# Kernel optimization log

Measured on AMD Instinct MI355X. Metric: run time of the kernel, lower is better.

The kernel has to match this reference:

```python
"""Hybrid bidirectional encoder block with parallel head groups (Hymba-style).

Each layer: RMSNorm -> ONE combined input projection whose columns are split between
  (A) a bidirectional gated linear attention group (GLA, chunked, low-rank data-dependent
      key-wise decay, separate decay parameters per direction, per-head RMS output norm)
  (B) a short gated convolution group  y = B * conv3(C * h)  (centred depthwise width-3)
Each group is multiplied by its own SiLU gate path (Mamba-block widening), the two group
outputs are concatenated over head groups and sent through ONE output projection, then a
plain residual add. A final RMSNorm closes the trunk.

Inputs:  x (BATCH, SEQ, D_MODEL) float32 plus per-layer parameters (leading DEPTH axis).
Output:  (BATCH, SEQ, D_MODEL)
"""
import jax, jax.numpy as jnp
from jax import lax
import numpy as np

D_MODEL = 1024
BATCH = 8
SEQ = 4096
DEPTH = 1

GLA_HEADS = 4
GLA_DK = 128
GLA_DV = 256
GLA_QK_W = GLA_HEADS * GLA_DK
GLA_V_W = GLA_HEADS * GLA_DV
GATE_RANK = 16
GATE_NORM = 16.0
CHUNK = 64
CONV_W = 1024
CONV_WIDTH = 3
MIX_W = GLA_V_W + CONV_W
SPLITS = [GLA_QK_W, GLA_QK_W, GLA_V_W, GLA_V_W, GATE_RANK, GATE_RANK,
          CONV_W, CONV_W, CONV_W, CONV_W]
IN_W = sum(SPLITS)
EPS = 1e-6


def rmsnorm(x, g):
    xf = x.astype(jnp.float32)
    y = xf * lax.rsqrt(jnp.mean(xf * xf, axis=-1, keepdims=True) + EPS)
    return (y * g.astype(jnp.float32)).astype(x.dtype)


def gla_direction(q, k, v, g, strict):
    """Chunked gated linear attention in one scan direction.
    q,k,g: (B,H,S,dk) float32, g = log decay (<=0); v: (B,H,S,dv).
    Output o_i = q_i^T S_i with S_i = sum_{j<=i (or j<i if strict)} diag(prod_{t=j+1..i} a_t) k_j v_j^T.
    """
    bsz, nh, s, dk = q.shape
    dv = v.shape[-1]
    n = s // CHUNK
    q = q.reshape(bsz, nh, n, CHUNK, dk)
    k = k.reshape(bsz, nh, n, CHUNK, dk)
    v = v.reshape(bsz, nh, n, CHUNK, dv)
    g = g.reshape(bsz, nh, n, CHUNK, dk)
    b = jnp.cumsum(g, axis=3)
    b_ref = b[:, :, :, CHUNK // 2:CHUNK // 2 + 1, :]
    att = jnp.einsum('bhncd,bhnjd->bhncj', q * jnp.exp(b - b_ref), k * jnp.exp(b_ref - b))
    mask = jnp.tril(jnp.ones((CHUNK, CHUNK), dtype=bool), k=-1 if strict else 0)
    att = jnp.where(mask, att, 0.0)
    o_intra = jnp.einsum('bhncj,bhnjv->bhncv', att, v)
    b_last = b[:, :, :, -1:, :]
    q_in = q * jnp.exp(b)
    k_out = k * jnp.exp(b_last - b)
    decay_chunk = jnp.exp(b_last[:, :, :, 0, :])
    xs = (jnp.moveaxis(q_in, 2, 0), jnp.moveaxis(k_out, 2, 0),
          jnp.moveaxis(v, 2, 0), jnp.moveaxis(decay_chunk, 2, 0))

    def step(state, inp):
        qc, kc, vc, dc = inp
        o = jnp.einsum('bhcd,bhdv->bhcv', qc, state)
        state = dc[..., None] * state + jnp.einsum('bhcd,bhcv->bhdv', kc, vc)
        return state, o

    s0 = jnp.zeros((bsz, nh, dk, dv), jnp.float32)
    _, o_inter = lax.scan(step, s0, xs)
    o = o_intra + jnp.moveaxis(o_inter, 0, 2)
    return o.reshape(bsz, nh, s, dv)


def to_heads(t, d):
    bsz, s, _ = t.shape
    return t.reshape(bsz, s, -1, d).transpose(0, 2, 1, 3)


def hybrid_mixer(h, w_in, w_gk_f, b_gk_f, w_gk_b, b_gk_b, gla_norm_g, conv_w, conv_b, w_out):
    bsz, s, _ = h.shape
    proj = jnp.einsum('bsd,de->bse', h, w_in)
    idx = np.cumsum(SPLITS)[:-1].tolist()
    (q, k, v, z_a, lr_f, lr_b, b_gate, c_gate, h_c, z_c) = jnp.split(proj, idx, axis=-1)
    f32 = jnp.float32
    q = to_heads(q.astype(f32), GLA_DK) * (GLA_DK ** -0.5)
    k = to_heads(k.astype(f32), GLA_DK)
    v = to_heads(v.astype(f32), GLA_DV)
    g_f = jax.nn.log_sigmoid(jnp.einsum('bsr,re->bse', lr_f.astype(f32), w_gk_f.astype(f32))
                             + b_gk_f.astype(f32)) / GATE_NORM
    g_b = jax.nn.log_sigmoid(jnp.einsum('bsr,re->bse', lr_b.astype(f32), w_gk_b.astype(f32))
                             + b_gk_b.astype(f32)) / GATE_NORM
    g_f = to_heads(g_f, GLA_DK)
    g_b = to_heads(g_b, GLA_DK)
    o_fwd = gla_direction(q, k, v, g_f, strict=False)
    flip = lambda t: jnp.flip(t, axis=2)
    o_bwd = flip(gla_direction(flip(q), flip(k), flip(v), flip(g_b), strict=True))
    o = o_fwd + o_bwd
    o = o * lax.rsqrt(jnp.mean(o * o, axis=-1, keepdims=True) + EPS) * gla_norm_g.astype(f32)
    y_a = o.transpose(0, 2, 1, 3).reshape(bsz, s, GLA_V_W)
    y_a = (y_a * jax.nn.silu(z_a.astype(f32))).astype(h.dtype)
    u = c_gate * h_c
    up = jnp.pad(u, ((0, 0), (1, 1), (0, 0)))
    conv = (conv_w[0] * up[:, :-2] + conv_w[1] * up[:, 1:-1] + conv_w[2] * up[:, 2:]) + conv_b
    y_c = b_gate * conv * jax.nn.silu(z_c)
    y = jnp.concatenate([y_a, y_c.astype(h.dtype)], axis=-1)
    return jnp.einsum('bse,ed->bsd', y, w_out)


def setup_inputs(seed: int = 0) -> dict:
    key = jax.random.key(seed)
    ks = jax.random.split(key, 14)
    nrm = lambda k_, shp, sc: jax.random.normal(k_, shp, jnp.float32) * sc
    return {
        "x": nrm(ks[0], (BATCH, SEQ, D_MODEL), 1.0),
        "norm_g": 1.0 + nrm(ks[1], (DEPTH, D_MODEL), 0.02),
        "w_in": nrm(ks[2], (DEPTH, D_MODEL, IN_W), D_MODEL ** -0.5),
        "w_gk_f": nrm(ks[3], (DEPTH, GATE_RANK, GLA_QK_W), GATE_RANK ** -0.5),
        "b_gk_f": nrm(ks[4], (DEPTH, GLA_QK_W), 0.1),
        "w_gk_b": nrm(ks[5], (DEPTH, GATE_RANK, GLA_QK_W), GATE_RANK ** -0.5),
        "b_gk_b": nrm(ks[6], (DEPTH, GLA_QK_W), 0.1),
        "gla_norm_g": 1.0 + nrm(ks[7], (DEPTH, GLA_DV), 0.02),
        "conv_w": nrm(ks[8], (DEPTH, CONV_WIDTH, CONV_W), CONV_WIDTH ** -0.5),
        "conv_b": nrm(ks[9], (DEPTH, CONV_W), 0.02),
        "w_out": nrm(ks[10], (DEPTH, MIX_W, D_MODEL), MIX_W ** -0.5),
        "final_g": 1.0 + nrm(ks[11], (D_MODEL,), 0.02),
    }


def reference(x, norm_g, w_in, w_gk_f, b_gk_f, w_gk_b, b_gk_b, gla_norm_g, conv_w, conv_b, w_out, final_g):
    for layer in range(DEPTH):
        h = rmsnorm(x, norm_g[layer])
        x = x + hybrid_mixer(h, w_in[layer], w_gk_f[layer], b_gk_f[layer], w_gk_b[layer],
                             b_gk_b[layer], gla_norm_g[layer], conv_w[layer], conv_b[layer],
                             w_out[layer])
    return rmsnorm(x, final_g)
```

## Files before the change

kernel.hip:

```cpp
#include <hip/hip_runtime.h>
#include <hip/hip_cooperative_groups.h>
#include <cstdio>
#include <cstdint>
namespace cg = cooperative_groups;
namespace pg8 {
#define PG8_LAS __attribute__((address_space(3)))
typedef unsigned short bf16_t;
typedef short bf16x8 __attribute__((ext_vector_type(8)));
typedef float f32x4 __attribute__((ext_vector_type(4)));
typedef unsigned u32x4 __attribute__((ext_vector_type(4)));
constexpr int BM = 256, BK = 64, HALF = 128, HTB = HALF * BK * 2  , STAGE_BYTES = 8 * HTB, NXCD = 8, WGM = 8;

__host__ __device__ __forceinline__ int lds_byte(int r, int c) { const int st = (r >> 4) * 2 + (c >> 5), rr = r & 15, cc = c & 31, ob = rr * 64 + cc * 2; return st * 1024 + (ob ^ (((ob >> 9) & 1) << 5)); }
__host__ __device__ __forceinline__ void stage_rc(int b, int& R, int& C) { const int st = b / 1024, sb = b % 1024, swz = sb ^ (((sb >> 9) & 1) << 5); R = (st >> 1) * 16 + swz / 64; C = (st & 1) * 32 + (swz % 64) / 2; }
__host__ __device__ __forceinline__ int perm32(int rho) { const int n = rho >> 4, i = rho & 15; return 8 * (i >> 2) + 4 * n + (i & 3); }

struct Unit { int pm, pn; };
struct Gemm { const bf16_t* A; const bf16_t* Bt; int M, N, K; };

struct StaticOrder {
    int nM, nN, nwg, G, c;
    __host__ __device__ void init(int M, int N, int G_, int c_) { nM = M / BM; nN = N / BM; nwg = nM * nN; G = G_; c = c_; }
    __host__ __device__ bool next(int i, Unit& u) const {
        const long L = (long)i * G + c; if (L >= nwg) return false;
// ... 140 lines not shown

constexpr int NB = 8, SEQ = 4096, DM = 1024, M = NB * SEQ;
constexpr int INW = 7200, NPAD = 7424, MIXW = 2048;
constexpr int CH = 64;
constexpr float EPS = 1e-6f;
constexpr int NPH = 6;
constexpr int LDS_BYTES = 158784;
constexpr int L_BARW = 158720;
constexpr size_t WS_BAR = 384 * 1024;
constexpr size_t MiB = (size_t)1 << 20;
constexpr size_t WS_SSQ = 0, WS_WOT = 1 * MiB, WS_LR = 5 * MiB, WS_EV = 9 * MiB, WS_WINT = 13 * MiB;
constexpr size_t WS_V = 32 * MiB, WS_ZA = 96 * MiB, WS_Y = 160 * MiB;
constexpr size_t WS_Q = 288 * MiB, WS_K = 320 * MiB, WS_U = 352 * MiB, WS_BZ = 416 * MiB;
constexpr size_t WS_OF = 288 * MiB, WS_OB = 352 * MiB, WS_END = 481 * MiB;

struct Ctx {
    const float *x, *norm_g, *w_in, *wgf, *bgf, *wgb, *bgb, *gng, *conv_w, *conv_b, *w_out, *final_g;
    float* out; float* ssq; unsigned* cnt; float* LR; float* EV;
    bf16_t *WOT, *WINT, *V, *ZA, *Y, *Q, *K, *U, *BZ, *OF, *OB, *XB, *QAF, *KAF, *QAB, *KAB;
};

typedef __bf16 bf16x2_t __attribute__((ext_vector_type(2)));
__device__ __forceinline__ unsigned pkbf(float lo, float hi) { const f32x2v v = {lo, hi}; const bf16x2_t b = __builtin_convertvector(v, bf16x2_t); return __builtin_bit_cast(unsigned, b); }
__device__ __forceinline__ float bflo(unsigned u) { return __uint_as_float(u << 16); }
__device__ __forceinline__ float bfhi(unsigned u) { return __uint_as_float(u & 0xffff0000u); }
__device__ __forceinline__ float silu_f(float z) { return z * __builtin_amdgcn_rcpf(1.0f + __builtin_amdgcn_exp2f(z * -1.4426950408889634f)); }
__device__ __forceinline__ float wave_sum(float v) {
#pragma unroll
    for (int o = 1; o < 64; o <<= 1) v += __shfl_xor(v, o);
    return v;
}

__device__ __forceinline__ int in_srccol(int nb) {
    const int pn = nb >> 3, wb = nb & 7;
    if (pn < 12) return nb * 32;
    if (pn < 20) { const int j = pn - 12; return wb < 4 ? 4128 + 128 * j + 32 * wb : 5152 + 128 * j + 32 * (wb - 4); }
    if (pn < 28) { const int j = pn - 20; return wb < 4 ? 3104 + 128 * j + 32 * wb : 6176 + 128 * j + 32 * (wb - 4); }
    return wb == 0 ? 3072 : -1;
}
__device__ __forceinline__ void p0_transpose_item(const float* W, int N, int K, bf16_t* WT, int k0, int srccol, int dstrow0, const float* gs, LAS float* scr, int lane) {
    float vv[32], gg[32];
    const int sc_ = srccol >= 0 ? srccol : 0;
#pragma unroll
    for (int i = 0; i < 32; ++i) { const int kk = 2 * i + (lane >> 5); vv[i] = W[(size_t)(k0 + kk) * N + sc_ + (lane & 31)]; gg[i] = gs ? gs[k0 + kk] : 1.0f; }
#pragma unroll
    for (int i = 0; i < 32; ++i) { const int kk = 2 * i + (lane >> 5); scr[kk * 33 + (lane & 31)] = srccol >= 0 ? vv[i] * gg[i] : 0.f; }
    asm volatile("s_waitcnt lgkmcnt(0)" ::: "memory");
    const int c = lane & 7;
#pragma unroll
    for (int j = 0; j < 4; ++j) { const int n = (lane >> 3) + 8 * j; const LAS float* s = scr + (8 * c) * 33 + n;
        u32x4 o; o.x = pkbf(s[0 * 33], s[1 * 33]); o.y = pkbf(s[2 * 33], s[3 * 33]); o.z = pkbf(s[4 * 33], s[5 * 33]); o.w = pkbf(s[6 * 33], s[7 * 33]);
        *(u32x4*)(WT + (size_t)(dstrow0 + n) * K + k0 + 8 * c) = o; }
    asm volatile("s_waitcnt lgkmcnt(0)" ::: "memory");
}
__device__ __forceinline__ void phase0(const Ctx& c, LAS unsigned char* lds) {
    const int tid = threadIdx.x, lane = tid & 63, w = tid >> 6;
    const int gw = blockIdx.x * 8 + w, NGW = gridDim.x * 8;
    LAS float* scr = (LAS float*)(lds + w * 16384);
    constexpr int I_IN = 16 * 232, I_OUT = 32 * 32;
    for (int it = gw; it < I_IN + I_OUT; it += NGW) {
        if (it < I_IN) { const int kb = it / 232, nb = it % 232; p0_transpose_item(c.w_in, INW, DM, c.WINT, 64 * kb, in_srccol(nb), 32 * nb, c.norm_g, scr, lane); }
        else { const int r = it - I_IN, kb = r / 32, nb = r % 32; p0_transpose_item(c.w_out, DM, MIXW, c.WOT, 64 * kb, 32 * nb, 32 * nb, nullptr, scr, lane); }
    }
    for (int i = blockIdx.x * 512 + tid; i < M; i += gridDim.x * 512) c.ssq[i] = 0.f;
    for (int i = blockIdx.x * 512 + tid; i < 256 * 64; i += gridDim.x * 512) c.cnt[i] = 0u;
    for (int m0 = gw * 8; m0 < M; m0 += NGW * 8) {
        f32x4 v[8][4];
#pragma unroll
        for (int rr = 0; rr < 8; ++rr) { const f32x4* xr = (const f32x4*)(c.x + (size_t)(m0 + rr) * DM) + lane;
#pragma unroll
            for (int j = 0; j < 4; ++j) v[rr][j] = __builtin_nontemporal_load(xr + 64 * j); }
#pragma unroll
        for (int rr = 0; rr < 8; ++rr) { float s = 0.f;
#pragma unroll
            for (int j = 0; j < 4; ++j) s += (v[rr][j].x * v[rr][j].x + v[rr][j].y * v[rr][j].y) + (v[rr][j].z * v[rr][j].z + v[rr][j].w * v[rr][j].w);
            const float rstd = 1.0f / sqrtf(wave_sum(s) * (1.0f / DM) + EPS);
            u32x2* o8 = (u32x2*)(c.XB + (size_t)(m0 + rr) * DM) + lane;
#pragma unroll
            for (int j = 0; j < 4; ++j) { u32x2 o; o.x = pkbf(v[rr][j].x * rstd, v[rr][j].y * rstd); o.y = pkbf(v[rr][j].z * rstd, v[rr][j].w * rstd); o8[64 * j] = o; } }
    }
}

struct EpiIn {
    static constexpr bool PERM = true, AFTER_DRAIN = false;
    unsigned char* ws;
    __device__ __forceinline__ void operator()(const f32x4 (&acc)[2][2][4][2], const pg8::Unit& u, int wr, int wc, int fr, int fq) const {
        bf16_t* const Q = (bf16_t*)(ws + WS_Q); bf16_t* const K = (bf16_t*)(ws + WS_K); bf16_t* const V = (bf16_t*)(ws + WS_V); bf16_t* const ZA = (bf16_t*)(ws + WS_ZA);
        bf16_t* const U = (bf16_t*)(ws + WS_U); bf16_t* const BZ = (bf16_t*)(ws + WS_BZ); float* const LR = (float*)(ws + WS_LR);
        const int pn = u.pn; const int row0 = u.pm * 256 + wr * 64 + fr; const int cl = wc * 32 + 8 * fq;
        if (pn >= 4 && pn < 8) {
            const int hh = pn - 4, cs = (wc & 1) * 32 + 8 * fq;
#pragma unroll
            for (int ai = 0; ai < 2; ++ai)
#pragma unroll
                for (int m = 0; m < 4; ++m) { const int row = row0 + ai * 128 + m * 16; const int bb = row >> 12, ss = row & 4095;
#pragma unroll
                    for (int bj = 0; bj < 2; ++bj) { const int dvs = 2 * bj + (wc >> 1); const f32x4 v0 = acc[ai][bj][m][0], v1 = acc[ai][bj][m][1];
                        u32x4 o; o.x = pkbf(v0[0], v0[1]); o.y = pkbf(v0[2], v0[3]); o.z = pkbf(v1[0], v1[1]); o.w = pkbf(v1[2], v1[3]);
                        __builtin_nontemporal_store(o, (u32x4*)(V + ((size_t)(((bb * 4 + hh) * 4 + dvs) * 4096 + ss)) * 64 + cs)); } }
        } else if (pn < 4) {
            bf16_t* base; int pitch, col; float sc = 1.0f;
            if (pn < 2) { base = Q; pitch = 512; col = pn * 256; sc = 0.08838834764831845f; }
            else { base = K; pitch = 512; col = (pn - 2) * 256; }
#pragma unroll
            for (int ai = 0; ai < 2; ++ai)
#pragma unroll
                for (int m = 0; m < 4; ++m) { bf16_t* rowp = base + (size_t)(row0 + ai * 128 + m * 16) * pitch + col + cl;
#pragma unroll
                    for (int bj = 0; bj < 2; ++bj) { const f32x4 v0 = acc[ai][bj][m][0] * sc, v1 = acc[ai][bj][m][1] * sc;
                        u32x4 o; o.x = pkbf(v0[0], v0[1]); o.y = pkbf(v0[2], v0[3]); o.z = pkbf(v1[0], v1[1]); o.w = pkbf(v1[2], v1[3]);
                        __builtin_nontemporal_store(o, (u32x4*)(rowp + bj * 128)); } }
        } else if (pn < 12) {
            const int col = (pn - 8) * 256;
#pragma unroll
            for (int ai = 0; ai < 2; ++ai)
#pragma unroll
                for (int m = 0; m < 4; ++m) { bf16_t* rowp = ZA + (size_t)(row0 + ai * 128 + m * 16) * 1024 + col + cl;
#pragma unroll
                    for (int bj = 0; bj < 2; ++bj) { const f32x4 v0 = acc[ai][bj][m][0], v1 = acc[ai][bj][m][1];
                        u32x4 o; o.x = pkbf(v0[0], v0[1]); o.y = pkbf(v0[2], v0[3]); o.z = pkbf(v1[0], v1[1]); o.w = pkbf(v1[2], v1[3]);
                        __builtin_nontemporal_store(o, (u32x4*)(rowp + bj * 128)); } }
        } else if (pn < 20) {
            const int col = (pn - 12) * 128;
#pragma unroll
            for (int ai = 0; ai < 2; ++ai)
#pragma unroll
                for (int m = 0; m < 4; ++m) { bf16_t* rowp = U + (size_t)(row0 + ai * 128 + m * 16) * 1024 + col + cl;
                    const f32x4 v0 = acc[ai][0][m][0] * acc[ai][1][m][0], v1 = acc[ai][0][m][1] * acc[ai][1][m][1];
                    u32x4 o; o.x = pkbf(v0[0], v0[1]); o.y = pkbf(v0[2], v0[3]); o.z = pkbf(v1[0], v1[1]); o.w = pkbf(v1[2], v1[3]);
                    __builtin_nontemporal_store(o, (u32x4*)rowp); }
        } else if (pn < 28) {
            const int col = (pn - 20) * 128;
#pragma unroll
            for (int ai = 0; ai < 2; ++ai)
#pragma unroll
                for (int m = 0; m < 4; ++m) { bf16_t* rowp = BZ + (size_t)(row0 + ai * 128 + m * 16) * 1024 + col + cl;
                    const f32x4 b0 = acc[ai][0][m][0], b1 = acc[ai][0][m][1], z0 = acc[ai][1][m][0], z1 = acc[ai][1][m][1];
                    u32x4 o; o.x = pkbf(b0[0] * silu_f(z0[0]), b0[1] * silu_f(z0[1])); o.y = pkbf(b0[2] * silu_f(z0[2]), b0[3] * silu_f(z0[3]));
                    o.z = pkbf(b1[0] * silu_f(z1[0]), b1[1] * silu_f(z1[1])); o.w = pkbf(b1[2] * silu_f(z1[2]), b1[3] * silu_f(z1[3]));
                    __builtin_nontemporal_store(o, (u32x4*)rowp); }
        } else {
            if (wc == 0) {
#pragma unroll
                for (int ai = 0; ai < 2; ++ai)
#pragma unroll
                    for (int m = 0; m < 4; ++m) { float* rowp = LR + (size_t)(row0 + ai * 128 + m * 16) * 32 + 8 * fq;
                        *(f32x4*)rowp = acc[ai][0][m][0]; *(f32x4*)(rowp + 4) = acc[ai][0][m][1]; }
            }
        }
    }
};

__device__ __forceinline__ float logsig16(float z) { const float zl = z * 1.4426950408889634f; return (fminf(zl, 0.f) - __builtin_amdgcn_logf(1.0f + __builtin_amdgcn_exp2f(-fabsf(zl)))) * 0.0625f; }
__device__ __forceinline__ void gla_pre_item(const Ctx& c, int item, int next_item, f32x4& lrv, const float (&wg0)[2][16], const float (&wg1)[2][16], const float (&bgv)[2][2], LAS unsigned char* lds) {
    const int h = item & 3, n = (item >> 2) & 63, b = item >> 8;
    const int tid = threadIdx.x, lane = tid & 63, w = __builtin_amdgcn_readfirstlane(tid >> 6);
    const size_t tb = (size_t)b * SEQ + (size_t)n * CH;
    LAS float* lrs = (LAS float*)lds;
    LAS float* tots = (LAS float*)(lds + 8192);
    LAS float* gref = (LAS float*)(lds + 16384);
    const int d = 2 * lane, col = h * 128 + d;
    *(LAS f32x4*)(lrs + tid * 4) = lrv;
    const int odd = lane & 1, colp = h * 128 + 2 * (lane & ~1);
    u32x2 qv[4], kv[4];
#pragma unroll
    for (int ip = 0; ip < 4; ++ip) { const size_t off = (tb + 8 * w + 2 * ip + odd) * 512 + colp; qv[ip] = *(const u32x2*)(c.Q + off); kv[ip] = *(const u32x2*)(c.K + off); }
    { const int ni = next_item >= 0 ? next_item : item; const int n2 = (ni >> 2) & 63, b2 = ni >> 8; lrv = *(const f32x4*)(c.LR + ((size_t)b2 * SEQ + (size_t)n2 * CH) * 32 + tid * 4); }
    __syncthreads();
    float g[2][8][2];
#pragma unroll
    for (int dir = 0; dir < 2; ++dir) {
#pragma unroll
        for (int i = 0; i < 8; ++i) { const LAS float* lr = lrs + (8 * w + i) * 32 + dir * 16; f32x2v z = {bgv[dir][0], bgv[dir][1]};
#pragma unroll
            for (int r4 = 0; r4 < 4; ++r4) { const f32x4 l = *(const LAS f32x4*)(lr + 4 * r4);
#pragma unroll
                for (int e = 0; e < 4; ++e) { const f32x2v wv = {wg0[dir][4 * r4 + e], wg1[dir][4 * r4 + e]}; const f32x2v lv = {l[e], l[e]}; z = __builtin_elementwise_fma(lv, wv, z); } }
            g[dir][i][0] = logsig16(z.x); g[dir][i][1] = logsig16(z.y); }
    }
#pragma unroll
    for (int dd = 0; dd < 2; ++dd) {
        float s = 0.f;
#pragma unroll
        for (int i = 0; i < 8; ++i) { s += g[0][i][dd]; g[0][i][dd] = s; }
        tots[(0 * 8 + w) * 128 + d + dd] = s;
        s = 0.f;
#pragma unroll
        for (int i = 7; i >= 0; --i) { s += g[1][i][dd]; g[1][i][dd] = s; }
        tots[(1 * 8 + w) * 128 + d + dd] = s;
    }
    if (w == 4) { gref[d] = g[0][0][0]; gref[d + 1] = g[0][0][1]; }
    if (w == 3) { gref[128 + d] = g[1][7][0]; gref[128 + d + 1] = g[1][7][1]; }
    __syncthreads();
    float pre[2][2], bref[2][2], ball[2][2];
#pragma unroll
    for (int dd = 0; dd < 2; ++dd) {
        float pf = 0.f, af = 0.f, rf = 0.f, pb = 0.f, ab = 0.f, rb = 0.f;
#pragma unroll
        for (int ww = 0; ww < 8; ++ww) { const float tf = tots[ww * 128 + d + dd], tbk = tots[(8 + ww) * 128 + d + dd];
            af += tf; ab += tbk; if (ww < w) pf += tf; if (ww > w) pb += tbk; if (ww < 4) rf += tf; if (ww > 3) rb += tbk; }
        pre[0][dd] = pf; pre[1][dd] = pb; ball[0][dd] = af; ball[1][dd] = ab;
        bref[0][dd] = rf + gref[d + dd]; bref[1][dd] = rb + gref[128 + d + dd];
    }
    if (w == 0) {
#pragma unroll
        for (int dir = 0; dir < 2; ++dir) { float* ev = c.EV + (size_t)((((b * 4 + h) * 2 + dir) * 64) + n) * 256;
            f32x2v e1; e1.x = __builtin_amdgcn_exp2f(bref[dir][0]); e1.y = __builtin_amdgcn_exp2f(bref[dir][1]);
            f32x2v e2; e2.x = __builtin_amdgcn_exp2f(ball[dir][0] - bref[dir][0]); e2.y = __builtin_amdgcn_exp2f(ball[dir][1] - bref[dir][1]);
            *(f32x2v*)(ev + d) = e1; *(f32x2v*)(ev + 128 + d) = e2; }
    }
    const size_t hbp = ((size_t)(b * 4 + h) * SEQ + (size_t)n * CH) * 128 + 2 * (lane & ~1);
#pragma unroll
    for (int ip = 0; ip < 4; ++ip) {
        const unsigned qr = __shfl_xor(odd ? qv[ip].x : qv[ip].y, 1), kr = __shfl_xor(odd ? kv[ip].x : kv[ip].y, 1);
        const unsigned qa = odd ? qr : qv[ip].x, qb = odd ? qv[ip].y : qr, ka = odd ? kr : kv[ip].x, kb = odd ? kv[ip].y : kr;
        const size_t off = hbp + (size_t)(8 * w + 2 * ip + odd) * 128;
#pragma unroll
        for (int dir = 0; dir < 2; ++dir) {
            const float ea0 = __builtin_amdgcn_exp2f(pre[dir][0] + g[dir][2 * ip][0] - bref[dir][0]), ea1 = __builtin_amdgcn_exp2f(pre[dir][1] + g[dir][2 * ip][1] - bref[dir][1]);
            const float eb0 = __builtin_amdgcn_exp2f(pre[dir][0] + g[dir][2 * ip + 1][0] - bref[dir][0]), eb1 = __builtin_amdgcn_exp2f(pre[dir][1] + g[dir][2 * ip + 1][1] - bref[dir][1]);
            const unsigned qoa = pkbf(bflo(qa) * ea0, bfhi(qa) * ea1), qob = pkbf(bflo(qb) * eb0, bfhi(qb) * eb1);
            const unsigned koa = pkbf(bflo(ka) * __builtin_amdgcn_rcpf(ea0), bfhi(ka) * __builtin_amdgcn_rcpf(ea1)), kob = pkbf(bflo(kb) * __builtin_amdgcn_rcpf(eb0), bfhi(kb) * __builtin_amdgcn_rcpf(eb1));
            const unsigned qx = __shfl_xor(odd ? qoa : qob, 1), kx = __shfl_xor(odd ? koa : kob, 1);
            u32x2 qo, ko; qo.x = odd ? qx : qoa; qo.y = odd ? qob : qx; ko.x = odd ? kx : koa; ko.y = odd ? kob : kx;
            *(u32x2*)((dir ? c.QAB : c.QAF) + off) = qo;
            *(u32x2*)((dir ? c.KAB : c.KAF) + off) = ko; }
    }
}
__device__ __forceinline__ void unpack8(const u32x4 u, float (&f)[8]) { f[0] = bflo(u.x); f[1] = bfhi(u.x); f[2] = bflo(u.y); f[3] = bfhi(u.y); f[4] = bflo(u.z); f[5] = bfhi(u.z); f[6] = bflo(u.w); f[7] = bfhi(u.w); }
__device__ __forceinline__ void conv_item(const Ctx& c, int cb) {
    const int tid = threadIdx.x, ch = (tid & 127) * 8, tq = tid >> 7;
    float w0[8], w1[8], w2[8], bb[8];
#pragma unroll
    for (int e = 0; e < 8; ++e) { w0[e] = c.conv_w[ch + e]; w1[e] = c.conv_w[1024 + ch + e]; w2[e] = c.conv_w[2048 + ch + e]; bb[e] = c.conv_b[ch + e]; }
    const size_t t0 = (size_t)cb * 64 + 16 * tq; const int pos0 = (int)(t0 % SEQ);
    const u32x4 zero4 = {0u, 0u, 0u, 0u};
    float prev[8], cur[8];
    { u32x4 up = *(const u32x4*)(c.U + (pos0 > 0 ? t0 - 1 : t0) * 1024 + ch); if (pos0 == 0) up = zero4; unpack8(up, prev); }
    unpack8(*(const u32x4*)(c.U + t0 * 1024 + ch), cur);
#pragma unroll
    for (int hb = 0; hb < 2; ++hb) {
        u32x4 un[8], bzr[8];
#pragma unroll
        for (int i = 0; i < 8; ++i) { const size_t t = t0 + 8 * hb + i;
            { const bool inb = (pos0 + 8 * hb + i + 1 < SEQ); un[i] = *(const u32x4*)(c.U + (inb ? t + 1 : t) * 1024 + ch); if (!inb) un[i] = zero4; }
            bzr[i] = *(const u32x4*)(c.BZ + t * 1024 + ch); }
#pragma unroll
        for (int i = 0; i < 8; ++i) { const size_t t = t0 + 8 * hb + i; float nxt[8], bz[8], y[8];
            unpack8(un[i], nxt); unpack8(bzr[i], bz);
#pragma unroll
            for (int e = 0; e < 8; ++e) { y[e] = bz[e] * (w0[e] * prev[e] + w1[e] * cur[e] + w2[e] * nxt[e] + bb[e]); prev[e] = cur[e]; cur[e] = nxt[e]; }
            u32x4 o; o.x = pkbf(y[0], y[1]); o.y = pkbf(y[2], y[3]); o.z = pkbf(y[4], y[5]); o.w = pkbf(y[6], y[7]);
            *(u32x4*)(c.Y + t * 2048 + 1024 + ch) = o; }
    }
}
__device__ __forceinline__ void phase2(const Ctx& c, LAS unsigned char* lds) {
    {
        const int G4 = (int)gridDim.x >> 2, h = (int)blockIdx.x & 3; int p = (int)blockIdx.x >> 2;
        if ((int)blockIdx.x < 4 * G4) {
            const int col = h * 128 + 2 * (threadIdx.x & 63);
            float wg0[2][16], wg1[2][16], bgv[2][2];
#pragma unroll
            for (int dir = 0; dir < 2; ++dir) { const float* Wg = dir ? c.wgb : c.wgf; const float* bg = dir ? c.bgb : c.bgf;
#pragma unroll
                for (int r = 0; r < 16; ++r) { const f32x2v t = *(const f32x2v*)(Wg + r * 512 + col); wg0[dir][r] = t.x; wg1[dir][r] = t.y; }
                const f32x2v bb = *(const f32x2v*)(bg + col); bgv[dir][0] = bb.x; bgv[dir][1] = bb.y; }
            f32x4 lrv = (f32x4){0.f, 0.f, 0.f, 0.f};
            if (p < 512) { const int n0 = p & 63, b0 = p >> 6; lrv = *(const f32x4*)(c.LR + ((size_t)b0 * SEQ + (size_t)n0 * CH) * 32 + threadIdx.x * 4); }
            for (; p < 512; p += G4) { const int pn = p + G4; gla_pre_item(c, p * 4 + h, pn < 512 ? pn * 4 + h : -1, lrv, wg0, wg1, bgv, lds); }
        }
    }
}

constexpr int L_SET = 44032, L_QA = 0, L_KA = 17408, L_V = 34816, L_ATT = 88064  , L_XT = 106496, L_EV = 123904  , L_CV = 125952;
typedef short s16x4 __attribute__((ext_vector_type(4)));
typedef short v4i16_t __attribute__((ext_vector_type(4)));
__device__ __forceinline__ bf16x8 lds16(LAS unsigned char* p) { return *(const LAS bf16x8*)p; }
__device__ __forceinline__ bf16x8 lds_tr(LAS unsigned char* p0, int pitch4) {
    const s16x4 lo = __builtin_bit_cast(s16x4, __builtin_amdgcn_ds_read_tr16_b64_v4i16((LAS v4i16_t*)p0));
    const s16x4 hi = __builtin_bit_cast(s16x4, __builtin_amdgcn_ds_read_tr16_b64_v4i16((LAS v4i16_t*)(p0 + pitch4)));
    return __builtin_shufflevector(lo, hi, 0, 1, 2, 3, 4, 5, 6, 7);
}
#define LDS_BAR() do { asm volatile("s_waitcnt lgkmcnt(0)" ::: "memory"); __builtin_amdgcn_s_barrier(); asm volatile("" ::: "memory"); } while (0)
struct ScanStage { u32x4 q[2], k[2], v, ev, cu0, cu1, cu2, cbz; };
__device__ __forceinline__ void scan_item(const Ctx& c, int item, LAS unsigned char* lds) {
    const int dvs = item & 3, dir = (item >> 2) & 1, h = (item >> 3) & 3, b = item >> 5;
    const int tid = threadIdx.x, lane = tid & 63, w = __builtin_amdgcn_readfirstlane(tid >> 6), r = lane & 15, q = lane >> 4;
    const bf16_t* QA = (dir ? c.QAB : c.QAF) + (size_t)(b * 4 + h) * SEQ * 128;
    const bf16_t* KA = (dir ? c.KAB : c.KAF) + (size_t)(b * 4 + h) * SEQ * 128;
    const bf16_t* Vh = c.V + (size_t)((b * 4 + h) * 4 + dvs) * SEQ * 64;
    bf16_t* O = dir ? c.Y + (size_t)b * SEQ * 2048 + h * 256 + dvs * 64 : c.OF + (size_t)((b * 4 + h) * 4 + dvs) * SEQ * 64;
    const int opitch = dir ? 2048 : 64;
    const float* EV = c.EV + (size_t)(((b * 4 + h) * 2 + dir) * 64) * 256;
    f32x4 T[4];
#pragma unroll
    for (int i = 0; i < 4; ++i) T[i] = (f32x4){0.f, 0.f, 0.f, 0.f};
    ScanStage R0, R1;
    const int cch = (tid & 127) * 8; const size_t ctok0 = (size_t)item * 128 + (tid >> 7);
    f32x4 cw0[2], cw1[2], cw2[2], cwb[2];
#pragma unroll
    for (int e = 0; e < 2; ++e) { cw0[e] = *(const f32x4*)(c.conv_w + cch + 4 * e); cw1[e] = *(const f32x4*)(c.conv_w + 1024 + cch + 4 * e); cw2[e] = *(const f32x4*)(c.conv_w + 2048 + cch + 4 * e); cwb[e] = *(const f32x4*)(c.conv_b + cch + 4 * e); }
    u32x2* const dummy = (u32x2*)((unsigned char*)c.ssq + 480 * MiB) + (size_t)blockIdx.x * 512 + tid;
#define SCAN_LOAD(R, ss, CV) do { const int nn_ = dir ? 63 - (ss) : (ss); \
        (R).q[0] = *(const u32x4*)(QA + (size_t)nn_ * 8192 + tid * 8); (R).q[1] = *(const u32x4*)(QA + (size_t)nn_ * 8192 + 4096 + tid * 8); \
        (R).k[0] = *(const u32x4*)(KA + (size_t)nn_ * 8192 + tid * 8); (R).k[1] = *(const u32x4*)(KA + (size_t)nn_ * 8192 + 4096 + tid * 8); \
        (R).v = *(const u32x4*)(Vh + (size_t)nn_ * 4096 + tid * 8); \
        (R).ev = *(const u32x4*)(EV + (size_t)nn_ * 256 + (tid & 63) * 4); \
        if (CV) { const size_t t_ = ctok0 + 4 * (((ss) - 1) >> 1); const int p_ = (int)(t_ & (SEQ - 1)); \
          (R).cu0 = *(const u32x4*)(c.U + (p_ > 0 ? t_ - 1 : t_) * 1024 + cch); (R).cu1 = *(const u32x4*)(c.U + t_ * 1024 + cch); \
          (R).cu2 = *(const u32x4*)(c.U + (p_ + 1 < SEQ ? t_ + 1 : t_) * 1024 + cch); (R).cbz = *(const u32x4*)(c.BZ + t_ * 1024 + cch); } } while (0)
#define SCAN_PUT(R, set, CV) do { LAS unsigned char* sb_ = lds + (set) * L_SET; \
        *(LAS u32x4*)(sb_ + L_QA + (tid >> 4) * 272 + (tid & 15) * 16) = (R).q[0]; *(LAS u32x4*)(sb_ + L_QA + (32 + (tid >> 4)) * 272 + (tid & 15) * 16) = (R).q[1]; \
        *(LAS u32x4*)(sb_ + L_KA + (tid >> 4) * 272 + (tid & 15) * 16) = (R).k[0]; *(LAS u32x4*)(sb_ + L_KA + (32 + (tid >> 4)) * 272 + (tid & 15) * 16) = (R).k[1]; \
        *(LAS u32x4*)(sb_ + L_V + (tid >> 3) * 144 + (tid & 7) * 16) = (R).v; \
        *(LAS u32x4*)(lds + L_EV + (set) * 1024 + (tid & 63) * 16) = (R).ev;     \
        if (CV) { *(LAS u32x4*)(lds + L_CV + tid * 16) = (R).cu0; *(LAS u32x4*)(lds + L_CV + 8192 + tid * 16) = (R).cu1; *(LAS u32x4*)(lds + L_CV + 16384 + tid * 16) = (R).cu2; *(LAS u32x4*)(lds + L_CV + 24576 + tid * 16) = (R).cbz; } } while (0)
    const int jt = w & 3, tt0 = 2 * (w >> 2), vt = w & 3;
    const int rowoff272 = r * 272 + q * 16, rowoff144 = r * 144 + q * 16;
    const int troff272 = (8 * q + ((lane >> 2) & 3)) * 272 + (lane & 3) * 8, troff144 = (8 * q + ((lane >> 2) & 3)) * 144 + (lane & 3) * 8;
    f32x4 e2prev = (f32x4){1.f, 1.f, 1.f, 1.f};
#define SCAN_ATT(setx, abuf) do { LAS unsigned char* sx_ = lds + (setx) * L_SET; LAS unsigned char* ab_ = lds + L_ATT + (abuf) * 9216; \
        f32x4 c0 = (f32x4){0.f, 0.f, 0.f, 0.f}, c1 = c0; \
        _Pragma("unroll") for (int ks = 0; ks < 4; ++ks) { \
            const bf16x8 a = lds16(sx_ + L_KA + (16 * jt) * 272 + rowoff272 + ks * 64); \
            const bf16x8 b0 = lds16(sx_ + L_QA + (16 * tt0) * 272 + rowoff272 + ks * 64); \
            const bf16x8 b1 = lds16(sx_ + L_QA + (16 * (tt0 + 1)) * 272 + rowoff272 + ks * 64); \
            c0 = MFMA16(a, b0, c0); c1 = MFMA16(a, b1, c1); } \
        const int j0 = 16 * jt + 4 * q; \
        _Pragma("unroll") for (int half = 0; half < 2; ++half) { const int t = 16 * (tt0 + half) + r; const f32x4 cc = half ? c1 : c0; float v[4]; \
            _Pragma("unroll") for (int i = 0; i < 4; ++i) { const int j = j0 + i; const bool keep = dir ? (j > t) : (j <= t); v[i] = keep ? cc[i] : 0.f; } \
            u32x2 o; o.x = pkbf(v[0], v[1]); o.y = pkbf(v[2], v[3]); \
            *(LAS u32x2*)(ab_ + t * 144 + j0 * 2) = o; } } while (0)
#define SCAN_CONV(pi) do { const size_t ct_ = ctok0 + 4 * (pi); const int cpos_ = (int)(ct_ & (SEQ - 1)); \
        u32x4 cup_ = *(const LAS u32x4*)(lds + L_CV + tid * 16); const u32x4 cuc_ = *(const LAS u32x4*)(lds + L_CV + 8192 + tid * 16); \
        u32x4 cun_ = *(const LAS u32x4*)(lds + L_CV + 16384 + tid * 16); const u32x4 cbz_ = *(const LAS u32x4*)(lds + L_CV + 24576 + tid * 16); \
        if (cpos_ == 0) cup_ = (u32x4){0u, 0u, 0u, 0u}; if (cpos_ + 1 >= SEQ) cun_ = (u32x4){0u, 0u, 0u, 0u}; \
        float up_[8], uc_[8], un_[8], bz_[8]; unpack8(cup_, up_); unpack8(cuc_, uc_); unpack8(cun_, un_); unpack8(cbz_, bz_); \
        float y_[8]; \
        _Pragma("unroll") for (int e = 0; e < 8; ++e) y_[e] = bz_[e] * (cw0[e >> 2][e & 3] * up_[e] + cw1[e >> 2][e & 3] * uc_[e] + cw2[e >> 2][e & 3] * un_[e] + cwb[e >> 2][e & 3]); \
        u32x4 yo; yo.x = pkbf(y_[0], y_[1]); yo.y = pkbf(y_[2], y_[3]); yo.z = pkbf(y_[4], y_[5]); yo.w = pkbf(y_[6], y_[7]); \
        *(u32x4*)(c.Y + ct_ * 2048 + 1024 + cch) = yo; } while (0)
    SCAN_LOAD(R0, 0, 0); SCAN_PUT(R0, 0, 0);
    SCAN_LOAD(R0, 1, 1); SCAN_LOAD(R1, 2, 0);
    LDS_BAR();
    SCAN_ATT(0, 0);
#pragma unroll
    for (int k = 0; k < 6; ++k) { asm volatile("" ::: "memory"); *dummy = (u32x2){0u, 0u}; }
    asm volatile("s_waitcnt lgkmcnt(0)" ::: "memory");
#define SCAN_STEP(s, R, CV) do { \
        LAS unsigned char* sb = lds + ((s) & 1) * L_SET; const int n = dir ? 63 - (s) : (s); \
        SCAN_PUT(R, ((s) + 1) & 1, CV); \
        SCAN_LOAD(R, ((s) + 3 < 64 ? (s) + 3 : 63), CV);   \
        { const f32x4 e1v_ = *(const LAS f32x4*)(lds + L_EV + ((s) & 1) * 1024 + (16 * w + 4 * q) * 4), e2v_ = *(const LAS f32x4*)(lds + L_EV + ((s) & 1) * 1024 + 512 + (16 * w + 4 * q) * 4); \
          const f32x4 fcur = e1v_ * e2prev; e2prev = e2v_; \
          _Pragma("unroll") for (int v2 = 0; v2 < 4; ++v2) { T[v2] = T[v2] * fcur; \
              u32x2 o; o.x = pkbf(T[v2][0], T[v2][1]); o.y = pkbf(T[v2][2], T[v2][3]); \
              *(LAS u32x2*)(lds + L_XT + (16 * v2 + r) * 272 + (16 * w + 4 * q) * 2) = o; } } \
        LDS_BAR(); \
        { LAS unsigned char* ab = lds + L_ATT + ((s) & 1) * 9216; \
            _Pragma("unroll") for (int ks = 0; ks < 2; ++ks) { \
                const bf16x8 a = lds_tr(sb + L_KA + (32 * ks) * 272 + troff272 + (16 * w) * 2, 4 * 272); \
                _Pragma("unroll") for (int v2 = 0; v2 < 4; ++v2) { const bf16x8 bb = lds_tr(sb + L_V + (32 * ks) * 144 + troff144 + (16 * v2) * 2, 4 * 144); T[v2] = MFMA16(a, bb, T[v2]); } } \
            f32x4 o0 = (f32x4){0.f, 0.f, 0.f, 0.f}, o1 = o0; \
            _Pragma("unroll") for (int ks = 0; ks < 2; ++ks) { \
                const bf16x8 a = lds_tr(sb + L_V + (32 * ks) * 144 + troff144 + (16 * vt) * 2, 4 * 144); \
                const bf16x8 b0 = lds16(ab + (16 * tt0) * 144 + rowoff144 + ks * 64); \
                const bf16x8 b1 = lds16(ab + (16 * (tt0 + 1)) * 144 + rowoff144 + ks * 64); \
                o0 = MFMA16(a, b0, o0); o1 = MFMA16(a, b1, o1); } \
            _Pragma("unroll") for (int ks = 0; ks < 4; ++ks) { \
                const bf16x8 a = lds16(lds + L_XT + (16 * vt) * 272 + rowoff272 + ks * 64); \
                const bf16x8 b0 = lds16(sb + L_QA + (16 * tt0) * 272 + rowoff272 + ks * 64); \
                const bf16x8 b1 = lds16(sb + L_QA + (16 * (tt0 + 1)) * 272 + rowoff272 + ks * 64); \
                o0 = MFMA16(a, b0, o0); o1 = MFMA16(a, b1, o1); } \
            u32x2 p0, p1; p0.x = pkbf(o0[0], o0[1]); p0.y = pkbf(o0[2], o0[3]); p1.x = pkbf(o1[0], o1[1]); p1.y = pkbf(o1[2], o1[3]); \
            *(u32x2*)(O + ((size_t)n * 64 + 16 * tt0 + r) * opitch + 16 * vt + 4 * q) = p0; \
            *(u32x2*)(O + ((size_t)n * 64 + 16 * (tt0 + 1) + r) * opitch + 16 * vt + 4 * q) = p1; \
        } \
        SCAN_ATT(((s) + 1) & 1, ((s) + 1) & 1); \
        if (CV) SCAN_CONV((s) >> 1); \
        LDS_BAR(); \
    } while (0)
    for (int s2 = 0; s2 < 64; s2 += 2) { SCAN_STEP(s2, R0, 1); SCAN_STEP(s2 + 1, R1, 0); }
#undef SCAN_ATT
#undef SCAN_CONV
#undef SCAN_STEP
#undef SCAN_LOAD
#undef SCAN_PUT
}
__device__ __forceinline__ void phase3(const Ctx& c, LAS unsigned char* lds) {
    const int G = gridDim.x, bx = blockIdx.x;
    const int vcu = (G % 8 == 0) ? (bx % 8) * (G / 8) + bx / 8 : bx;
    for (int it = vcu; it < 256; it += G) scan_item(c, it, lds);
}

__device__ __forceinline__ void phase4(const Ctx& c) {
    const int tid = threadIdx.x, lane = tid & 63, w = tid >> 6;
    const int gw = blockIdx.x * 8 + w, NGW = gridDim.x * 8;
    const int hh = lane >> 4, dvs = (lane >> 2) & 3, kk = lane & 3;
    float gn[16];
#pragma unroll
    for (int e = 0; e < 16; ++e) gn[e] = c.gng[(lane & 15) * 16 + e];
    for (int m0 = gw * 2; m0 < M; m0 += NGW * 2) {
        u32x4 ra[2][2], rb[2][2], rz[2][2];
#pragma unroll
        for (int rr = 0; rr < 2; ++rr) { const int m = m0 + rr; const int bb = m >> 12, ss = m & 4095;
            const size_t ooff = ((size_t)(((bb * 4 + hh) * 4 + dvs) * 4096 + ss)) * 64 + kk * 16; const size_t zoff = (size_t)m * 1024 + lane * 16;
            ra[rr][0] = __builtin_nontemporal_load((const u32x4*)(c.OF + ooff)); ra[rr][1] = __builtin_nontemporal_load((const u32x4*)(c.OF + ooff + 8));
            rb[rr][0] = *(const u32x4*)(c.Y + (size_t)m * 2048 + lane * 16); rb[rr][1] = *(const u32x4*)(c.Y + (size_t)m * 2048 + lane * 16 + 8);
            rz[rr][0] = __builtin_nontemporal_load((const u32x4*)(c.ZA + zoff)); rz[rr][1] = __builtin_nontemporal_load((const u32x4*)(c.ZA + zoff + 8)); }
#pragma unroll
        for (int rr = 0; rr < 2; ++rr) { const int m = m0 + rr;
            float a[16], bq[16], z[16];
            { float t[8]; unpack8(ra[rr][0], t); for (int e = 0; e < 8; ++e) a[e] = t[e]; unpack8(ra[rr][1], t); for (int e = 0; e < 8; ++e) a[8 + e] = t[e]; }
            { float t[8]; unpack8(rb[rr][0], t); for (int e = 0; e < 8; ++e) bq[e] = t[e]; unpack8(rb[rr][1], t); for (int e = 0; e < 8; ++e) bq[8 + e] = t[e]; }
            { float t[8]; unpack8(rz[rr][0], t); for (int e = 0; e < 8; ++e) z[e] = t[e]; unpack8(rz[rr][1], t); for (int e = 0; e < 8; ++e) z[8 + e] = t[e]; }
            float s = 0.f;
#pragma unroll
            for (int e = 0; e < 16; ++e) { a[e] += bq[e]; s += a[e] * a[e]; }
#pragma unroll
            for (int o = 1; o < 16; o <<= 1) s += __shfl_xor(s, o);
            const float rs = 1.0f / sqrtf(s * (1.0f / 256.0f) + EPS);
            float y[16];
// ... 197 lines not shown
```

Measured before the change: 887.2 us.

## Compute GLA low-rank decay projection with bf16 MFMA instead of scalar FMAs

The low-rank gate projection (rank 16 to 128 per head, both directions) in the GLA preprocessing phase now runs as MFMA16 bf16 matrix ops. The weights are preloaded once as an A operand and the results are staged through an LDS tile, replacing a per-thread 2x16x8 scalar FMA loop that needed 64 weight registers. The Q/K loads and stores are also simplified to per-lane 32-bit accesses without lane shuffles. This adds an extra barrier and an LDS round trip, and rounding the gate inputs and weights to bf16 may reduce decay precision. The narrower global accesses may coalesce less efficiently.

Result: no change. 872.0 us, median of 2 (-1.7%).

```diff
diff --git a/kernel.hip b/kernel.hip
--- a/kernel.hip
+++ b/kernel.hip
@@ -316,7 +316,7 @@
 };
 
 __device__ __forceinline__ float logsig16(float z) { const float zl = z * 1.4426950408889634f; return (fminf(zl, 0.f) - __builtin_amdgcn_logf(1.0f + __builtin_amdgcn_exp2f(-fabsf(zl)))) * 0.0625f; }
-__device__ __forceinline__ void gla_pre_item(const Ctx& c, int item, int next_item, f32x4& lrv, const float (&wg0)[2][16], const float (&wg1)[2][16], const float (&bgv)[2][2], LAS unsigned char* lds) {
+__device__ __forceinline__ void gla_pre_item(const Ctx& c, int item, int next_item, f32x4& lrv, const bf16x8 Aop, const float (&bgv)[2][2], LAS unsigned char* lds) {
     const int h = item & 3, n = (item >> 2) & 63, b = item >> 8;
     const int tid = threadIdx.x, lane = tid & 63, w = __builtin_amdgcn_readfirstlane(tid >> 6);
     const size_t tb = (size_t)b * SEQ + (size_t)n * CH;
@@ -325,23 +325,26 @@
     LAS float* gref = (LAS float*)(lds + 16384);
     const int d = 2 * lane, col = h * 128 + d;
     *(LAS f32x4*)(lrs + tid * 4) = lrv;
-    const int odd = lane & 1, colp = h * 128 + 2 * (lane & ~1);
-    u32x2 qv[4], kv[4];
-#pragma unroll
-    for (int ip = 0; ip < 4; ++ip) { const size_t off = (tb + 8 * w + 2 * ip + odd) * 512 + colp; qv[ip] = *(const u32x2*)(c.Q + off); kv[ip] = *(const u32x2*)(c.K + off); }
+    unsigned qu[8], ku[8];
+#pragma unroll
+    for (int i = 0; i < 8; ++i) { const size_t off = (tb + 8 * w + i) * 512 + col; qu[i] = *(const unsigned*)(c.Q + off); ku[i] = *(const unsigned*)(c.K + off); }
     { const int ni = next_item >= 0 ? next_item : item; const int n2 = (ni >> 2) & 63, b2 = ni >> 8; lrv = *(const f32x4*)(c.LR + ((size_t)b2 * SEQ + (size_t)n2 * CH) * 32 + tid * 4); }
     __syncthreads();
+    LAS float* Zs = (LAS float*)(lds + 20480);
+    { const int r16 = lane & 15, q = lane >> 4; const u32x4 z4 = {0u, 0u, 0u, 0u}; const f32x4 zero = {0.f, 0.f, 0.f, 0.f};
+#pragma unroll
+      for (int tt = 0; tt < 4; ++tt) { const LAS float* lr = lrs + (16 * tt + r16) * 32 + 8 * q; const f32x4 l0 = *(const LAS f32x4*)lr, l1 = *(const LAS f32x4*)(lr + 4);
+          u32x4 bu; bu.x = pkbf(l0.x, l0.y); bu.y = pkbf(l0.z, l0.w); bu.z = pkbf(l1.x, l1.y); bu.w = pkbf(l1.z, l1.w);
+          const u32x4 bfw = q < 2 ? bu : z4, bbw = q < 2 ? z4 : bu;
+          const f32x4 zf = MFMA16(Aop, __builtin_bit_cast(bf16x8, bfw), zero), zb = MFMA16(Aop, __builtin_bit_cast(bf16x8, bbw), zero);
+          *(LAS f32x4*)(Zs + (size_t)(16 * tt + r16) * 132 + 16 * w + 4 * q) = zf; *(LAS f32x4*)(Zs + (size_t)(64 + 16 * tt + r16) * 132 + 16 * w + 4 * q) = zb; } }
+    __syncthreads();
     float g[2][8][2];
 #pragma unroll
-    for (int dir = 0; dir < 2; ++dir) {
-#pragma unroll
-        for (int i = 0; i < 8; ++i) { const LAS float* lr = lrs + (8 * w + i) * 32 + dir * 16; f32x2v z = {bgv[dir][0], bgv[dir][1]};
-#pragma unroll
-            for (int r4 = 0; r4 < 4; ++r4) { const f32x4 l = *(const LAS f32x4*)(lr + 4 * r4);
-#pragma unroll
-                for (int e = 0; e < 4; ++e) { const f32x2v wv = {wg0[dir][4 * r4 + e], wg1[dir][4 * r4 + e]}; const f32x2v lv = {l[e], l[e]}; z = __builtin_elementwise_fma(lv, wv, z); } }
-            g[dir][i][0] = logsig16(z.x); g[dir][i][1] = logsig16(z.y); }
-    }
+    for (int dir = 0; dir < 2; ++dir)
+#pragma unroll
+        for (int i = 0; i < 8; ++i) { const f32x2v z = *(const LAS f32x2v*)(Zs + (size_t)(dir * 64 + 8 * w + i) * 132 + d);
+            g[dir][i][0] = logsig16(z.x + bgv[dir][0]); g[dir][i][1] = logsig16(z.y + bgv[dir][1]); }
 #pragma unroll
     for (int dd = 0; dd < 2; ++dd) {
         float s = 0.f;
@@ -373,22 +376,16 @@
             f32x2v e2; e2.x = __builtin_amdgcn_exp2f(ball[dir][0] - bref[dir][0]); e2.y = __builtin_amdgcn_exp2f(ball[dir][1] - bref[dir][1]);
             *(f32x2v*)(ev + d) = e1; *(f32x2v*)(ev + 128 + d) = e2; }
     }
-    const size_t hbp = ((size_t)(b * 4 + h) * SEQ + (size_t)n * CH) * 128 + 2 * (lane & ~1);
-#pragma unroll
-    for (int ip = 0; ip < 4; ++ip) {
-        const unsigned qr = __shfl_xor(odd ? qv[ip].x : qv[ip].y, 1), kr = __shfl_xor(odd ? kv[ip].x : kv[ip].y, 1);
-        const unsigned qa = odd ? qr : qv[ip].x, qb = odd ? qv[ip].y : qr, ka = odd ? kr : kv[ip].x, kb = odd ? kv[ip].y : kr;
-        const size_t off = hbp + (size_t)(8 * w + 2 * ip + odd) * 128;
+    const size_t hb = ((size_t)(b * 4 + h) * SEQ + (size_t)n * CH) * 128 + d;
+#pragma unroll
+    for (int i = 0; i < 8; ++i) { const size_t off = hb + (size_t)(8 * w + i) * 128;
+        const float q0 = bflo(qu[i]), q1 = bfhi(qu[i]), k0 = bflo(ku[i]), k1 = bfhi(ku[i]);
 #pragma unroll
         for (int dir = 0; dir < 2; ++dir) {
-            const float ea0 = __builtin_amdgcn_exp2f(pre[dir][0] + g[dir][2 * ip][0] - bref[dir][0]), ea1 = __builtin_amdgcn_exp2f(pre[dir][1] + g[dir][2 * ip][1] - bref[dir][1]);
-            const float eb0 = __builtin_amdgcn_exp2f(pre[dir][0] + g[dir][2 * ip + 1][0] - bref[dir][0]), eb1 = __builtin_amdgcn_exp2f(pre[dir][1] + g[dir][2 * ip + 1][1] - bref[dir][1]);
-            const unsigned qoa = pkbf(bflo(qa) * ea0, bfhi(qa) * ea1), qob = pkbf(bflo(qb) * eb0, bfhi(qb) * eb1);
-            const unsigned koa = pkbf(bflo(ka) * __builtin_amdgcn_rcpf(ea0), bfhi(ka) * __builtin_amdgcn_rcpf(ea1)), kob = pkbf(bflo(kb) * __builtin_amdgcn_rcpf(eb0), bfhi(kb) * __builtin_amdgcn_rcpf(eb1));
-            const unsigned qx = __shfl_xor(odd ? qoa : qob, 1), kx = __shfl_xor(odd ? koa : kob, 1);
-            u32x2 qo, ko; qo.x = odd ? qx : qoa; qo.y = odd ? qob : qx; ko.x = odd ? kx : koa; ko.y = odd ? kob : kx;
-            *(u32x2*)((dir ? c.QAB : c.QAF) + off) = qo;
-            *(u32x2*)((dir ? c.KAB : c.KAF) + off) = ko; }
+            const float e0 = __builtin_amdgcn_exp2f(pre[dir][0] + g[dir][i][0] - bref[dir][0]), e1 = __builtin_amdgcn_exp2f(pre[dir][1] + g[dir][i][1] - bref[dir][1]);
+            const float r0 = __builtin_amdgcn_rcpf(e0), r1 = __builtin_amdgcn_rcpf(e1);
+            *(unsigned*)((dir ? c.QAB : c.QAF) + off) = pkbf(q0 * e0, q1 * e1);
+            *(unsigned*)((dir ? c.KAB : c.KAF) + off) = pkbf(k0 * r0, k1 * r1); }
     }
 }
 __device__ __forceinline__ void unpack8(const u32x4 u, float (&f)[8]) { f[0] = bflo(u.x); f[1] = bfhi(u.x); f[2] = bflo(u.y); f[3] = bfhi(u.y); f[4] = bflo(u.z); f[5] = bfhi(u.z); f[6] = bflo(u.w); f[7] = bfhi(u.w); }
@@ -423,15 +420,18 @@
         const int G4 = (int)gridDim.x >> 2, h = (int)blockIdx.x & 3; int p = (int)blockIdx.x >> 2;
         if ((int)blockIdx.x < 4 * G4) {
             const int col = h * 128 + 2 * (threadIdx.x & 63);
-            float wg0[2][16], wg1[2][16], bgv[2][2];
-#pragma unroll
-            for (int dir = 0; dir < 2; ++dir) { const float* Wg = dir ? c.wgb : c.wgf; const float* bg = dir ? c.bgb : c.bgf;
-#pragma unroll
-                for (int r = 0; r < 16; ++r) { const f32x2v t = *(const f32x2v*)(Wg + r * 512 + col); wg0[dir][r] = t.x; wg1[dir][r] = t.y; }
-                const f32x2v bb = *(const f32x2v*)(bg + col); bgv[dir][0] = bb.x; bgv[dir][1] = bb.y; }
+            float bgv[2][2];
+#pragma unroll
+            for (int dir = 0; dir < 2; ++dir) { const float* bg = dir ? c.bgb : c.bgf; const f32x2v bb = *(const f32x2v*)(bg + col); bgv[dir][0] = bb.x; bgv[dir][1] = bb.y; }
+            bf16x8 Aop;
+            { const int lane_ = threadIdx.x & 63, w_ = __builtin_amdgcn_readfirstlane(threadIdx.x >> 6), q_ = lane_ >> 4; const float* Wsrc = q_ < 2 ? c.wgf : c.wgb;
+              const int dcol = h * 128 + 16 * w_ + (lane_ & 15), r0 = 8 * (q_ & 1); float t_[8];
+#pragma unroll
+              for (int j = 0; j < 8; ++j) t_[j] = Wsrc[(r0 + j) * 512 + dcol];
+              u32x4 au; au.x = pkbf(t_[0], t_[1]); au.y = pkbf(t_[2], t_[3]); au.z = pkbf(t_[4], t_[5]); au.w = pkbf(t_[6], t_[7]); Aop = __builtin_bit_cast(bf16x8, au); }
             f32x4 lrv = (f32x4){0.f, 0.f, 0.f, 0.f};
             if (p < 512) { const int n0 = p & 63, b0 = p >> 6; lrv = *(const f32x4*)(c.LR + ((size_t)b0 * SEQ + (size_t)n0 * CH) * 32 + threadIdx.x * 4); }
-            for (; p < 512; p += G4) { const int pn = p + G4; gla_pre_item(c, p * 4 + h, pn < 512 ? pn * 4 + h : -1, lrv, wg0, wg1, bgv, lds); }
+            for (; p < 512; p += G4) { const int pn = p + G4; gla_pre_item(c, p * 4 + h, pn < 512 ? pn * 4 + h : -1, lrv, Aop, bgv, lds); }
         }
     }
 }
```
